# Optimization experiments

Hardware: AMD Instinct MI355X
Metric: run time of the kernel (lower is better)

## Reference

```python
"""Hybrid bidirectional encoder layer (post-norm DeepNorm), applied with shared weights to two request groups.

Inputs:  x_prompt (BATCH, SEQ, D_MODEL), x_sample (DEC_BATCH, DEC_SEQ, D_MODEL), per-layer weights with leading DEPTH axis.
Outputs: (y_prompt (BATCH, SEQ, D_MODEL), y_sample (DEC_BATCH, DEC_SEQ, D_MODEL)).

Per layer:
  proj = x @ w_in, columns partitioned into [diff-attn q | diff-attn k | diff-attn v | win q | win k | win v | gate_a | gate_b]
  branch A: differential attention (8 heads, two softmax maps per head, learned lambda, per-head RMSNorm, ALiBi)
  branch B: windowed GQA (16 q heads / 4 kv heads, |t-s| <= 128, learned per-head sink logit, ALiBi), banded blocks
  mix = (sigmoid(gate_a) * (A @ w_br_a) + sigmoid(gate_b) * (B @ w_br_b)) @ w_out
  x = LayerNorm(alpha * x + mix);  x = LayerNorm(alpha * x + relu(x @ w_ff1 + b_ff1)^2 @ w_ff2 + b_ff2)
"""
import math
import jax, jax.numpy as jnp
from jax import lax
import numpy as np

D_MODEL = 1024
BATCH = 8
SEQ = 8192
DEPTH = 1
DEC_BATCH = 2
DEC_SEQ = 16384

DA_HEADS = 8
DA_HEAD_DIM = 64
DA_Q = DA_HEADS * 2 * DA_HEAD_DIM
DA_K = DA_HEADS * 2 * DA_HEAD_DIM
DA_V = DA_HEADS * 2 * DA_HEAD_DIM
WG_HEADS = 16
WG_KV_HEADS = 4
WG_HEAD_DIM = 64
WG_Q = WG_HEADS * WG_HEAD_DIM
WG_KV = WG_KV_HEADS * WG_HEAD_DIM
WINDOW = 128
BLOCK = 128
N_BRANCH = 2
GATE_COLS = N_BRANCH * D_MODEL
IN_COLS = DA_Q + DA_K + DA_V + WG_Q + 2 * WG_KV + GATE_COLS
IN_SPLITS = (DA_Q, DA_Q + DA_K, DA_Q + DA_K + DA_V, DA_Q + DA_K + DA_V + WG_Q,
             DA_Q + DA_K + DA_V + WG_Q + WG_KV, DA_Q + DA_K + DA_V + WG_Q + 2 * WG_KV)
D_FF = 4 * D_MODEL
DEEPNORM_ALPHA = (2.0 * DEPTH) ** 0.25
DEEPNORM_BETA = (8.0 * DEPTH) ** -0.25
LN_EPS = 1e-5
NEG_BIG = -1e30


def alibi_slopes(n_heads):
    return jnp.asarray(2.0 ** (-8.0 * np.arange(1, n_heads + 1) / n_heads), dtype=jnp.float32)


def layer_norm(x, g, b):
    xf = x.astype(jnp.float32)
    mu = jnp.mean(xf, axis=-1, keepdims=True)
    xc = xf - mu
    var = jnp.mean(xc * xc, axis=-1, keepdims=True)
    return (xc * lax.rsqrt(var + LN_EPS) * g.astype(jnp.float32) + b.astype(jnp.float32)).astype(x.dtype)


def diff_attention(q, k, v, lam, lam_init, subln_g):
    """q, k: (B, S, H, 2, dh); v: (B, S, H, 2*dh). Dense bidirectional, swept in 128-query blocks."""
    B, S, H, _, dh = q.shape
    nb = S // BLOCK
    scale = dh ** -0.5
    slopes = alibi_slopes(H)
    kpos = jnp.arange(S, dtype=jnp.float32)
    qb = q.reshape(B, nb, BLOCK, H, 2, dh).transpose(1, 0, 2, 3, 4, 5)

    def one_block(args):
        i, qi = args
        qpos = (i * BLOCK + jnp.arange(BLOCK)).astype(jnp.float32)
        bias = -slopes[:, None, None] * jnp.abs(qpos[:, None] - kpos[None, :])
        s = jnp.einsum('bqhcd,bkhcd->bchqk', qi, k).astype(jnp.float32) * scale + bias
        p = jax.nn.softmax(s, axis=-1)
        a = p[:, 0] - lam * p[:, 1]
        return jnp.einsum('bhqk,bkhe->bqhe', a.astype(v.dtype), v)

    o = lax.map(one_block, (jnp.arange(nb), qb))
    o = o.transpose(1, 0, 2, 3, 4).reshape(B, S, H, 2 * dh)
    of = o.astype(jnp.float32)
    of = of * lax.rsqrt(jnp.mean(of * of, axis=-1, keepdims=True) + LN_EPS)
    of = of * subln_g.astype(jnp.float32) * (1.0 - lam_init)
    return of.astype(v.dtype).reshape(B, S, H * 2 * dh)


def window_attention(q, k, v, sink):
    """q: (B, S, H, dh); k, v: (B, S, G, dh). Each token attends to |t-s| <= WINDOW, plus a per-head sink logit."""
    B, S, H, dh = q.shape
    G = k.shape[2]
    R = H // G
    nb = S // BLOCK
    scale = dh ** -0.5
    qb = q.reshape(B, nb, BLOCK, G, R, dh)
    pad = ((0, 0), (BLOCK, BLOCK), (0, 0), (0, 0))

    def bands(t):
        tp = jnp.pad(t, pad).reshape(B, nb + 2, BLOCK, G, dh)
        return jnp.concatenate([tp[:, :-2], tp[:, 1:-1], tp[:, 2:]], axis=2)

    kb = bands(k)
    vb = bands(v)
    qi = jnp.arange(BLOCK)
    kj = jnp.arange(3 * BLOCK)
    rel = qi[:, None] - kj[None, :] + BLOCK
    dist = jnp.abs(rel).astype(jnp.float32)
    spos = jnp.arange(nb)[:, None] * BLOCK - BLOCK + kj[None, :]
    valid = (jnp.abs(rel) <= WINDOW)[None] & ((spos >= 0) & (spos < S))[:, None, :]
    slopes = alibi_slopes(H).reshape(G, R)
    s = jnp.einsum('bnqgrd,bnkgd->bngrqk', qb, kb).astype(jnp.float32) * scale
    s = s - slopes[:, :, None, None] * dist
    s = jnp.where(valid[None, :, None, None], s, NEG_BIG)
    sk = sink.astype(jnp.float32).reshape(G, R)[None, None, :, :, None, None]
    m = jnp.maximum(jnp.max(s, axis=-1, keepdims=True), sk)
    e = jnp.exp(s - m)
    p = e / (jnp.sum(e, axis=-1, keepdims=True) + jnp.exp(sk - m))
    o = jnp.einsum('bngrqk,bnkgd->bnqgrd', p.astype(v.dtype), vb)
    return o.reshape(B, S, H * dh)


def encoder_layer(x, l, w_in, b_gate, lam_q1, lam_k1, lam_q2, lam_k2, subln_g, sink_logit,
                  w_br_a, w_br_b, w_out, ln1_g, ln1_b, w_ff1, b_ff1, w_ff2, b_ff2, ln2_g, ln2_b):
    B, S, _ = x.shape
    proj = jnp.einsum('bsd,de->bse', x, w_in)
    da_q, da_k, da_v, wg_q, wg_k, wg_v, g_ab = jnp.split(proj, IN_SPLITS, axis=-1)

    lam_init = 0.8 - 0.6 * math.exp(-0.3 * l)
    lam = (jnp.exp(jnp.sum(lam_q1.astype(jnp.float32) * lam_k1.astype(jnp.float32)))
           - jnp.exp(jnp.sum(lam_q2.astype(jnp.float32) * lam_k2.astype(jnp.float32))) + lam_init)
    o_a = diff_attention(da_q.reshape(B, S, DA_HEADS, 2, DA_HEAD_DIM),
                         da_k.reshape(B, S, DA_HEADS, 2, DA_HEAD_DIM),
                         da_v.reshape(B, S, DA_HEADS, 2 * DA_HEAD_DIM),
                         lam, lam_init, subln_g)

    o_b = window_attention(wg_q.reshape(B, S, WG_HEADS, WG_HEAD_DIM),
                           wg_k.reshape(B, S, WG_KV_HEADS, WG_HEAD_DIM),
                           wg_v.reshape(B, S, WG_KV_HEADS, WG_HEAD_DIM),
                           sink_logit)

    gates = jax.nn.sigmoid(g_ab.astype(jnp.float32) + b_gate.astype(jnp.float32)).astype(x.dtype)
    g_a, g_b = jnp.split(gates, 2, axis=-1)
    merged = g_a * jnp.einsum('bse,ed->bsd', o_a, w_br_a) + g_b * jnp.einsum('bse,ed->bsd', o_b, w_br_b)
    mix = jnp.einsum('bsd,de->bse', merged, w_out)
    x = layer_norm(DEEPNORM_ALPHA * x + mix, ln1_g, ln1_b)

    h = jax.nn.relu(jnp.einsum('bsd,df->bsf', x, w_ff1) + b_ff1)
    f = jnp.einsum('bsf,fd->bsd', h * h, w_ff2) + b_ff2
    return layer_norm(DEEPNORM_ALPHA * x + f, ln2_g, ln2_b)


def setup_inputs(seed: int = 0) -> dict:
    key = jax.random.key(seed)
    ks = jax.random.split(key, 24)
    nrm = jax.random.normal
    f32 = jnp.float32
    col_scale = jnp.concatenate([
        jnp.ones((DA_Q + DA_K,), f32),
        jnp.full((DA_V,), DEEPNORM_BETA, f32),
        jnp.ones((WG_Q + WG_KV,), f32),
        jnp.full((WG_KV,), DEEPNORM_BETA, f32),
        jnp.ones((GATE_COLS,), f32)])
    w_in = nrm(ks[2], (DEPTH, D_MODEL, IN_COLS), f32) * (D_MODEL ** -0.5) * col_scale
    return {
        "x_prompt": nrm(ks[0], (BATCH, SEQ, D_MODEL), f32),
        "x_sample": nrm(ks[1], (DEC_BATCH, DEC_SEQ, D_MODEL), f32),
        "w_in": w_in,
        "b_gate": 0.02 * nrm(ks[3], (DEPTH, GATE_COLS), f32),
        "lam_q1": 0.1 * nrm(ks[4], (DEPTH, DA_HEAD_DIM), f32),
        "lam_k1": 0.1 * nrm(ks[5], (DEPTH, DA_HEAD_DIM), f32),
        "lam_q2": 0.1 * nrm(ks[6], (DEPTH, DA_HEAD_DIM), f32),
        "lam_k2": 0.1 * nrm(ks[7], (DEPTH, DA_HEAD_DIM), f32),
        "subln_g": 1.0 + 0.02 * nrm(ks[8], (DEPTH, 2 * DA_HEAD_DIM), f32),
        "sink_logit": 0.5 * nrm(ks[9], (DEPTH, WG_HEADS), f32),
        "w_br_a": nrm(ks[10], (DEPTH, DA_HEADS * 2 * DA_HEAD_DIM, D_MODEL), f32) * ((DA_HEADS * 2 * DA_HEAD_DIM) ** -0.5) * DEEPNORM_BETA,
        "w_br_b": nrm(ks[11], (DEPTH, WG_Q, D_MODEL), f32) * (WG_Q ** -0.5) * DEEPNORM_BETA,
        "w_out": nrm(ks[12], (DEPTH, D_MODEL, D_MODEL), f32) * (D_MODEL ** -0.5) * DEEPNORM_BETA,
        "ln1_g": 1.0 + 0.02 * nrm(ks[13], (DEPTH, D_MODEL), f32),
        "ln1_b": 0.02 * nrm(ks[14], (DEPTH, D_MODEL), f32),
        "w_ff1": nrm(ks[15], (DEPTH, D_MODEL, D_FF), f32) * (D_MODEL ** -0.5) * DEEPNORM_BETA,
        "b_ff1": 0.02 * nrm(ks[16], (DEPTH, D_FF), f32),
        "w_ff2": nrm(ks[17], (DEPTH, D_FF, D_MODEL), f32) * (D_FF ** -0.5) * DEEPNORM_BETA,
        "b_ff2": 0.02 * nrm(ks[18], (DEPTH, D_MODEL), f32),
        "ln2_g": 1.0 + 0.02 * nrm(ks[19], (DEPTH, D_MODEL), f32),
        "ln2_b": 0.02 * nrm(ks[20], (DEPTH, D_MODEL), f32),
    }


def reference(x_prompt, x_sample, w_in, b_gate, lam_q1, lam_k1, lam_q2, lam_k2, subln_g, sink_logit,
              w_br_a, w_br_b, w_out, ln1_g, ln1_b, w_ff1, b_ff1, w_ff2, b_ff2, ln2_g, ln2_b):
    def run(x):
        for l in range(DEPTH):
            x = encoder_layer(x, l, w_in[l], b_gate[l], lam_q1[l], lam_k1[l], lam_q2[l], lam_k2[l],
                              subln_g[l], sink_logit[l], w_br_a[l], w_br_b[l], w_out[l],
                              ln1_g[l], ln1_b[l], w_ff1[l], b_ff1[l], w_ff2[l], b_ff2[l], ln2_g[l], ln2_b[l])
        return x

    y_prompt = run(x_prompt)
    y_sample = run(x_sample)
    return (y_prompt, y_sample)
```

## Files before the change

kernel.hip:

```cpp
#include <hip/hip_runtime.h>
#include <hip/hip_cooperative_groups.h>
#include <cstdio>
#include <cstdint>
namespace cg = cooperative_groups;

namespace pg8 {
#define PG8_LAS __attribute__((address_space(3)))
typedef unsigned short bf16_t;
typedef short bf16x8 __attribute__((ext_vector_type(8)));
typedef float f32x4 __attribute__((ext_vector_type(4)));
typedef unsigned u32x4 __attribute__((ext_vector_type(4)));
constexpr int BM = 256, BK = 64, HALF = 128, HTB = HALF * BK * 2  , STAGE_BYTES = 8 * HTB, NXCD = 8, WGM = 8;

__host__ __device__ __forceinline__ int lds_byte(int r, int c) { const int st = (r >> 4) * 2 + (c >> 5), rr = r & 15, cc = c & 31, ob = rr * 64 + cc * 2; return st * 1024 + (ob ^ (((ob >> 9) & 1) << 5)); }
__host__ __device__ __forceinline__ void stage_rc(int b, int& R, int& C) { const int st = b / 1024, sb = b % 1024, swz = sb ^ (((sb >> 9) & 1) << 5); R = (st >> 1) * 16 + swz / 64; C = (st & 1) * 32 + (swz % 64) / 2; }
__host__ __device__ __forceinline__ int perm32(int rho) { const int n = rho >> 4, i = rho & 15; return 8 * (i >> 2) + 4 * n + (i & 3); }

struct Unit { int pm, pn; };
struct Gemm { const bf16_t* A; const bf16_t* Bt; int M, N, K, lda, ldb; };

struct StaticOrder {
    int nM, nN, nwg, G, c;
    __host__ __device__ void init(int M, int N, int G_, int c_) { nM = M / BM; nN = N / BM; nwg = nM * nN; G = G_; c = c_; }
    __host__ __device__ bool next(int i, Unit& u) const {
// ... 250 lines not shown
#undef PG8_SB
#undef PG8_STAGE
#undef PG8_LDA
#undef PG8_LDB
#undef PG8_MMA
#undef PG8_WAIT_V
#undef PG8_WAIT_L
#undef PG8_BAR
#undef PG8_SCHED
}
}

namespace att {
#define ATT_LAS __attribute__((address_space(3)))
typedef unsigned short bf16_t;
typedef short bf16x8 __attribute__((ext_vector_type(8)));
typedef short s16x4 __attribute__((ext_vector_type(4)));
typedef float f32x16 __attribute__((ext_vector_type(16)));
typedef unsigned u32x4 __attribute__((ext_vector_type(4)));
typedef unsigned u32x2 __attribute__((ext_vector_type(2)));
typedef ATT_LAS unsigned char* ldsp;
constexpr float LOG2E = 1.4426950408889634f;
constexpr float QSCALE = 0.125f * LOG2E;
constexpr float LN_EPS = 1e-5f;
#define ATT_MFMA(a, b, c) __builtin_amdgcn_mfma_f32_32x32x16_bf16((a), (b), (c), 0, 0, 0)
__device__ __forceinline__ s16x4 vtr(ldsp p) { return __builtin_bit_cast(s16x4, __builtin_amdgcn_ds_read_tr16_b64_v4i16((ATT_LAS s16x4*)p)); }
__device__ __forceinline__ bf16x8 pack_frag(const f32x16& x, int s8) {
    u32x4 p; p.x = pg8::pk_bf16(x[s8], x[s8 + 1]); p.y = pg8::pk_bf16(x[s8 + 2], x[s8 + 3]); p.z = pg8::pk_bf16(x[s8 + 4], x[s8 + 5]); p.w = pg8::pk_bf16(x[s8 + 6], x[s8 + 7]);
    return __builtin_bit_cast(bf16x8, p);
}
__device__ __forceinline__ int voff(int key, int ch  ) { return (ch >> 2) * 4096 + (key >> 4) * 1024 + ((key >> 3) & 1) * 512 + (key & 7) * 64 + (ch & 3) * 16; }

constexpr int DKP = 272;
constexpr int DKBUF = 64 * DKP, DVBUF = 64 * 256, DBUF = DKBUF + DVBUF;
constexpr int DXOFF = 2 * DBUF;
constexpr int D_LDS = DXOFF + 65536;

__device__ __forceinline__ void diff_unit(ldsp lds, const bf16_t* Qp, const bf16_t* Kp, const bf16_t* Vp, bf16_t* Op,
                                          long rowbase, int S, int h, int qblk, float lam, const float* __restrict__ subln_g, const unsigned* stats  ) {
    int tid_ = threadIdx.x; asm volatile("" : "+v"(tid_));
    const int tid = tid_, lane = tid & 63, r = lane & 31, hh = lane >> 5;
    const int wid = __builtin_amdgcn_readfirstlane(tid >> 6), c = wid >> 2, qsub = wid & 3;
    const int q0 = qblk * 128, qpos = q0 + qsub * 32 + r;
    const float nslope2 = -LOG2E * __builtin_amdgcn_exp2f(-(float)(h + 1));
    bf16x8 qf[4];
    { const bf16_t* qptr = Qp + (size_t)(rowbase + qpos) * 1024 + h * 128 + c * 64 + hh * 8;
#pragma unroll
      for (int ks = 0; ks < 4; ++ks) qf[ks] = *(const bf16x8*)(qptr + ks * 16); }
    const int skey = tid >> 4, sch = tid & 15;
    const bf16_t* kg = Kp + (size_t)(rowbase + skey) * 1024 + h * 128 + sch * 8;
    const bf16_t* vg = Vp + (size_t)(rowbase + skey) * 1024 + h * 128 + sch * 8;
    const int NT = S / 64;
    int tlo, thi; bool fast;
    { float b2 = 0.f;
#pragma unroll
      for (int cc = 0; cc < 2; ++cc) { const float qn = __uint_as_float(stats[h * 4 + cc * 2]) + __uint_as_float(stats[h * 4 + cc * 2 + 1]);
          const float kn = __uint_as_float(stats[32 + h * 4 + cc * 2]) + __uint_as_float(stats[32 + h * 4 + cc * 2 + 1]); b2 = fmaxf(b2, qn * kn); }
      const float B = 1.02f * sqrtf(b2); fast = __builtin_amdgcn_readfirstlane((int)(B <= 60.f)) != 0;
      float dcf = (80.f + 2.f * B) / (-nslope2) + 2.f; if (!(dcf < (float)S)) dcf = (float)S;
      const int dc = (int)dcf; const int lo = q0 - dc, hi2 = q0 + 127 + dc;
      tlo = lo <= 0 ? 0 : (lo >> 6); thi = (hi2 >> 6) > NT - 1 ? NT - 1 : (hi2 >> 6);
      tlo = __builtin_amdgcn_readfirstlane(tlo); thi = __builtin_amdgcn_readfirstlane(thi); }
    const int kl0r = skey * DKP + sch * 16, kl1r = (skey + 32) * DKP + sch * 16, vl0r = voff(skey, sch), vl1r = voff(skey + 32, sch);
    float l = 0.f;
    f32x16 o[4];
#pragma unroll
    for (int eb = 0; eb < 4; ++eb)
#pragma unroll
        for (int i = 0; i < 16; ++i) o[eb][i] = 0.f;
    const int kread = r * DKP + c * 128 + hh * 16;
    const int vreadr = (4 * hh + ((lane & 15) >> 2)) * 64 + ((lane >> 4) & 1) * 32 + (lane & 3) * 8;
    if (fast) {
        const float slope2 = -nslope2; const int qw0 = q0 + qsub * 32;
        typedef float f32x2 __attribute__((ext_vector_type(2)));
        constexpr int RK = 0, RV = 65536, RS = 16384;
        const int krow = 4 * wid + (lane >> 4);
        const bf16_t* kgd = Kp + (size_t)(rowbase + krow) * 1024 + h * 128 + (((lane & 15) ^ (krow & 15)) * 8);
        const bf16_t* vgd = Vp + (size_t)(rowbase + 16 * (wid & 3) + (lane >> 2)) * 1024 + h * 128 + ((wid >> 2) * 4 + (lane & 3)) * 8;
#define DF_DMA(g, l) __builtin_amdgcn_global_load_lds((const unsigned*)(g), (ATT_LAS unsigned*)(l), 16, 0, 0)
#define DF_DMAK(tt, slot) do { const bf16_t* g_ = kgd + (size_t)(tt) * 64 * 1024; const ldsp l_ = lds + RK + (slot) * RS + wid * 1024; DF_DMA(g_, l_); DF_DMA(g_ + 32 * 1024, l_ + 8192); } while (0)
#define DF_DMAV(tt, slot) do { const bf16_t* g_ = vgd + (size_t)(tt) * 64 * 1024; const ldsp l_ = lds + RV + (slot) * RS + wid * 1024; DF_DMA(g_, l_); DF_DMA(g_ + 64, l_ + 8192); } while (0)
#define DF_CF(i) ((float)(((i) & 3) + 8 * ((i) >> 2)))
#define DF_INIT(S0, S1, tt) do { const int tb_ = (tt) * 64; const float db_ = (float)(tb_ + 4 * hh - qpos); \
        if (tb_ + 63 < qw0 || tb_ > qw0 + 31) { const float a_ = (tb_ + 63 < qw0) ? slope2 : -slope2, bl_ = a_ * db_;   \
            _Pragma("unroll") for (int i = 0; i < 16; ++i) { S0[i] = __builtin_fmaf(a_, DF_CF(i), bl_); S1[i] = __builtin_fmaf(a_, DF_CF(i) + 32.f, bl_); } } \
        else { _Pragma("unroll") for (int i = 0; i < 16; ++i) { S0[i] = nslope2 * __builtin_fabsf(db_ + DF_CF(i)); S1[i] = nslope2 * __builtin_fabsf(db_ + DF_CF(i) + 32.f); } } } while (0)
#define DF_VLOAD(ARR, vb, eb) do { _Pragma("unroll") for (int kk = 0; kk < 4; ++kk) { const s16x4 lo_ = vtr((vb) + (eb) * 4096 + kk * 1024), hi_ = vtr((vb) + (eb) * 4096 + kk * 1024 + 512); \
        ARR[kk] = __builtin_shufflevector(lo_, hi_, 0, 1, 2, 3, 4, 5, 6, 7); } } while (0)
#define DF_SB() __builtin_amdgcn_sched_barrier(0)
#define DF_CL(tt) ((tt) < thi ? (tt) : thi)
        f32x2 l2 = {0.f, 0.f};
        const int n = thi - tlo + 1;
        int koff[4];
#pragma unroll
        for (int ks = 0; ks < 4; ++ks) koff[ks] = r * 256 + (((c * 8 + 2 * ks + hh) ^ (r & 15)) << 4);
        DF_DMAK(tlo, 0); DF_DMAV(tlo, 3);
        DF_DMAK(DF_CL(tlo + 1), 1); DF_DMAV(tlo, 0);
        DF_DMAK(DF_CL(tlo + 2), 2); DF_DMAV(DF_CL(tlo + 1), 1);
        f32x16 s0, s1; bf16x8 pf[4];
#pragma unroll
        for (int kk = 0; kk < 4; ++kk) pf[kk] = (bf16x8){0, 0, 0, 0, 0, 0, 0, 0};
        for (int j = 0; j < n; ++j) {
            const int T = tlo + j;
            asm volatile("s_waitcnt vmcnt(8)" ::: "memory"); __builtin_amdgcn_s_barrier(); asm volatile("" ::: "memory");
            DF_DMAK(DF_CL(T + 3), (j + 3) & 3); DF_DMAV(DF_CL(T + 2), (j + 2) & 3);
            DF_INIT(s0, s1, T);
            const ldsp kb_ = lds + RK + (j & 3) * RS;
            const ldsp vb_ = lds + RV + ((j + 3) & 3) * RS + vreadr;
            bf16x8 kf[8], vA[4], vB[4];
#pragma unroll
            for (int ks = 0; ks < 4; ++ks) { kf[2 * ks] = *(const ATT_LAS bf16x8*)(kb_ + koff[ks]); kf[2 * ks + 1] = *(const ATT_LAS bf16x8*)(kb_ + koff[ks] + 8192); }
            DF_VLOAD(vA, vb_, 0);
            DF_SB();
#pragma unroll
            for (int ks = 0; ks < 4; ++ks) { s0 = ATT_MFMA(kf[2 * ks], qf[ks], s0); s1 = ATT_MFMA(kf[2 * ks + 1], qf[ks], s1); }
            DF_VLOAD(vB, vb_, 1);
            DF_SB();
#pragma unroll
            for (int kk = 0; kk < 4; ++kk) o[0] = ATT_MFMA(vA[kk], pf[kk], o[0]);
#pragma unroll
            for (int i = 0; i < 8; ++i) s0[i] = __builtin_amdgcn_exp2f(s0[i]);
            DF_VLOAD(vA, vb_, 2);
            DF_SB();
#pragma unroll
            for (int kk = 0; kk < 4; ++kk) o[1] = ATT_MFMA(vB[kk], pf[kk], o[1]);
#pragma unroll
            for (int i = 8; i < 16; ++i) s0[i] = __builtin_amdgcn_exp2f(s0[i]);
            DF_VLOAD(vB, vb_, 3);
            DF_SB();
#pragma unroll
            for (int kk = 0; kk < 4; ++kk) o[2] = ATT_MFMA(vA[kk], pf[kk], o[2]);
#pragma unroll
            for (int i = 0; i < 8; ++i) s1[i] = __builtin_amdgcn_exp2f(s1[i]);
#pragma unroll
            for (int i = 0; i < 8; ++i) l2 += (f32x2){s0[2 * i], s0[2 * i + 1]};
            DF_SB();
#pragma unroll
            for (int kk = 0; kk < 4; ++kk) o[3] = ATT_MFMA(vB[kk], pf[kk], o[3]);
#pragma unroll
            for (int i = 8; i < 16; ++i) s1[i] = __builtin_amdgcn_exp2f(s1[i]);
            DF_SB();
#pragma unroll
            for (int i = 0; i < 8; ++i) l2 += (f32x2){s1[2 * i], s1[2 * i + 1]};
            pf[0] = pack_frag(s0, 0); pf[1] = pack_frag(s0, 8); pf[2] = pack_frag(s1, 0); pf[3] = pack_frag(s1, 8);
        }
        asm volatile("s_waitcnt vmcnt(0)" ::: "memory"); __builtin_amdgcn_s_barrier(); asm volatile("" ::: "memory");
        { const ldsp vb_ = lds + RV + ((n - 1) & 3) * RS + vreadr;
#pragma unroll
          for (int eb = 0; eb < 4; ++eb)
#pragma unroll
              for (int kk = 0; kk < 4; ++kk) { const s16x4 lo_ = vtr(vb_ + eb * 4096 + kk * 1024), hi_ = vtr(vb_ + eb * 4096 + kk * 1024 + 512);
                  o[eb] = ATT_MFMA(__builtin_shufflevector(lo_, hi_, 0, 1, 2, 3, 4, 5, 6, 7), pf[kk], o[eb]); } }
        l = l2.x + l2.y;
        __syncthreads();
#undef DF_DMA
#undef DF_DMAK
#undef DF_DMAV
#undef DF_CF
#undef DF_INIT
#undef DF_VLOAD
#undef DF_SB
#undef DF_CL
    } else {
    u32x4 sk0, sk1, sv0, sv1;
    const int kl0 = kl0r, kl1 = kl1r, vl0 = DKBUF + vl0r, vl1 = DKBUF + vl1r, vread = DKBUF + vreadr;
    float m = -1e30f;
    { const size_t go = (size_t)tlo * 64 * 1024;
      sk0 = *(const u32x4*)(kg + go); sk1 = *(const u32x4*)(kg + go + 32 * 1024); sv0 = *(const u32x4*)(vg + go); sv1 = *(const u32x4*)(vg + go + 32 * 1024); }
    *(ATT_LAS u32x4*)(lds + kl0) = sk0; *(ATT_LAS u32x4*)(lds + kl1) = sk1; *(ATT_LAS u32x4*)(lds + vl0) = sv0; *(ATT_LAS u32x4*)(lds + vl1) = sv1;
    __syncthreads();
    for (int t = tlo; t <= thi; ++t) {
        const int bsel = (t - tlo) & 1;
        const ldsp cur = lds + bsel * DBUF;
        const bool more = (t < thi);
        if (more) { const size_t go = (size_t)(t + 1) * 64 * 1024;
            sk0 = *(const u32x4*)(kg + go); sk1 = *(const u32x4*)(kg + go + 32 * 1024); sv0 = *(const u32x4*)(vg + go); sv1 = *(const u32x4*)(vg + go + 32 * 1024); }
        f32x16 s0, s1;
#pragma unroll
        for (int i = 0; i < 16; ++i) { s0[i] = 0.f; s1[i] = 0.f; }
#pragma unroll
        for (int ks = 0; ks < 4; ++ks) {
            const bf16x8 k0 = *(const ATT_LAS bf16x8*)(cur + kread + ks * 32);
            const bf16x8 k1 = *(const ATT_LAS bf16x8*)(cur + kread + 32 * DKP + ks * 32);
            s0 = ATT_MFMA(k0, qf[ks], s0); s1 = ATT_MFMA(k1, qf[ks], s1);
        }
        const float dbase = (float)(t * 64 + 4 * hh - qpos);
        float mx = -1e30f;
#pragma unroll
        for (int i = 0; i < 16; ++i) { const float d0 = dbase + (float)((i & 3) + 8 * (i >> 2));
            s0[i] = __builtin_fmaf(nslope2, __builtin_fabsf(d0), s0[i]); s1[i] = __builtin_fmaf(nslope2, __builtin_fabsf(d0 + 32.f), s1[i]);
            mx = fmaxf(mx, fmaxf(s0[i], s1[i])); }
        mx = fmaxf(mx, __shfl_xor(mx, 32));
        if (__any(mx > m)) { const float mn = fmaxf(m, mx), al = __builtin_amdgcn_exp2f(m - mn); m = mn; l *= al;
#pragma unroll
            for (int eb = 0; eb < 4; ++eb) o[eb] *= al; }
        float rs = 0.f;
#pragma unroll
        for (int i = 0; i < 16; ++i) { s0[i] = __builtin_amdgcn_exp2f(s0[i] - m); s1[i] = __builtin_amdgcn_exp2f(s1[i] - m); rs += s0[i] + s1[i]; }
        l += rs;
        bf16x8 pf[4]; pf[0] = pack_frag(s0, 0); pf[1] = pack_frag(s0, 8); pf[2] = pack_frag(s1, 0); pf[3] = pack_frag(s1, 8);
#pragma unroll
        for (int eb = 0; eb < 4; ++eb)
#pragma unroll
            for (int kk = 0; kk < 4; ++kk) {
                const s16x4 lo = vtr(cur + vread + eb * 4096 + kk * 1024), hi = vtr(cur + vread + eb * 4096 + kk * 1024 + 512);
                const bf16x8 vf = __builtin_shufflevector(lo, hi, 0, 1, 2, 3, 4, 5, 6, 7);
                o[eb] = ATT_MFMA(vf, pf[kk], o[eb]);
            }
        if (more) { const ldsp nx = lds + (bsel ^ 1) * DBUF;
            *(ATT_LAS u32x4*)(nx + kl0) = sk0; *(ATT_LAS u32x4*)(nx + kl1) = sk1; *(ATT_LAS u32x4*)(nx + vl0) = sv0; *(ATT_LAS u32x4*)(nx + vl1) = sv1; }
        __syncthreads();
    }
    }
    l += __shfl_xor(l, 32);
    const float inv = 1.f / l;
    ATT_LAS float* X = (ATT_LAS float*)(lds + DXOFF) + qsub * 4096 + lane;
    if (c == 1) {
#pragma unroll
        for (int eb = 0; eb < 4; ++eb)
#pragma unroll
            for (int i = 0; i < 16; ++i) X[(eb * 16 + i) * 64] = o[eb][i] * inv;
    }
    __syncthreads();
    if (c == 0) {
        float ss = 0.f;
#pragma unroll
        for (int eb = 0; eb < 4; ++eb)
#pragma unroll
            for (int i = 0; i < 16; ++i) { const float v = o[eb][i] * inv - lam * X[(eb * 16 + i) * 64]; o[eb][i] = v; ss += v * v; }
        ss += __shfl_xor(ss, 32);
        const float rn = 0.8f * __builtin_amdgcn_rsqf(ss * (1.f / 128.f) + LN_EPS);
        bf16_t* orow = Op + (size_t)(rowbase + qpos) * 1024 + h * 128 + 4 * hh;
#pragma unroll
        for (int eb = 0; eb < 4; ++eb)
#pragma unroll
            for (int g4 = 0; g4 < 4; ++g4) { const int e0 = eb * 32 + 8 * g4;
                const float4 gv = *(const float4*)(subln_g + e0 + 4 * hh);
                u32x2 w; w.x = pg8::pk_bf16(o[eb][4 * g4] * rn * gv.x, o[eb][4 * g4 + 1] * rn * gv.y); w.y = pg8::pk_bf16(o[eb][4 * g4 + 2] * rn * gv.z, o[eb][4 * g4 + 3] * rn * gv.w);
                *(u32x2*)(orow + e0) = w; }
    }
    __syncthreads();
}

constexpr int WKP = 144;
constexpr int WKBUF = 64 * WKP, WVBUF = 64 * 128, WBUF = WKBUF + WVBUF;

__device__ __forceinline__ void win_unit(ldsp lds, const bf16_t* Qp, const bf16_t* Kp, const bf16_t* Vp, bf16_t* Op,
                                         long rowbase, int S, int hq, int qblk, const float* __restrict__ sink) {
    int tid_ = threadIdx.x; asm volatile("" : "+v"(tid_));
    const int tid = tid_, lane = tid & 63, r = lane & 31, hh = lane >> 5;
    const int wid = __builtin_amdgcn_readfirstlane(tid >> 6), g = hq >> 2;
    const int q0 = qblk * 256, qw0 = q0 + wid * 32, qpos = qw0 + r;
    const float nslope2 = -LOG2E * __builtin_amdgcn_exp2f(-0.5f * (float)(hq + 1));
    bf16x8 qf[4];
    { const bf16_t* qptr = Qp + (size_t)(rowbase + qpos) * 1024 + hq * 64 + hh * 8;
#pragma unroll
      for (int ks = 0; ks < 4; ++ks) qf[ks] = *(const bf16x8*)(qptr + ks * 16); }
    const int skey = tid >> 3, sch = tid & 7;
    const bf16_t* kg = Kp + (size_t)(rowbase + skey) * 256 + g * 64 + sch * 8;
    const bf16_t* vg = Vp + (size_t)(rowbase + skey) * 256 + g * 64 + sch * 8;
    const int kl = skey * WKP + sch * 16, vl = WKBUF + voff(skey, sch);
    const int NT = S / 64;
    int tlo = q0 / 64 - 2; if (tlo < 0) tlo = 0;
    int thi = q0 / 64 + 5; if (thi > NT - 1) thi = NT - 1;
    u32x4 sk, sv;
    sk = *(const u32x4*)(kg + (size_t)tlo * 64 * 256); sv = *(const u32x4*)(vg + (size_t)tlo * 64 * 256);
    *(ATT_LAS u32x4*)(lds + kl) = sk; *(ATT_LAS u32x4*)(lds + vl) = sv;
    __syncthreads();
    float m = -1e30f, l = 0.f;
    f32x16 o[2];
#pragma unroll
    for (int eb = 0; eb < 2; ++eb)
#pragma unroll
        for (int i = 0; i < 16; ++i) o[eb][i] = 0.f;
    const int kread = r * WKP + hh * 16;
    const int vread = WKBUF + (4 * hh + ((lane & 15) >> 2)) * 64 + ((lane >> 4) & 1) * 32 + (lane & 3) * 8;
    for (int t = tlo; t <= thi; ++t) {
        const int b = (t - tlo) & 1;
        const ldsp cur = lds + b * WBUF;
        const bool more = (t < thi);
        if (more) { const size_t go = (size_t)(t + 1) * 64 * 256; sk = *(const u32x4*)(kg + go); sv = *(const u32x4*)(vg + go); }
        const bool active = (t * 64 + 63 >= qw0 - 128) && (t * 64 <= qw0 + 31 + 128);
        if (active) {
            f32x16 s0, s1;
#pragma unroll
            for (int i = 0; i < 16; ++i) { s0[i] = 0.f; s1[i] = 0.f; }
#pragma unroll
            for (int ks = 0; ks < 4; ++ks) {
                const bf16x8 k0 = *(const ATT_LAS bf16x8*)(cur + kread + ks * 32);
                const bf16x8 k1 = *(const ATT_LAS bf16x8*)(cur + kread + 32 * WKP + ks * 32);
                s0 = ATT_MFMA(k0, qf[ks], s0); s1 = ATT_MFMA(k1, qf[ks], s1);
            }
            const float dbase = (float)(t * 64 + 4 * hh - qpos);
            float mx = -INFINITY;
#pragma unroll
            for (int i = 0; i < 16; ++i) { const float d0 = __builtin_fabsf(dbase + (float)((i & 3) + 8 * (i >> 2))), d1 = __builtin_fabsf(dbase + (float)(32 + (i & 3) + 8 * (i >> 2)));
                s0[i] = d0 <= 128.f ? __builtin_fmaf(nslope2, d0, s0[i]) : -INFINITY; s1[i] = d1 <= 128.f ? __builtin_fmaf(nslope2, d1, s1[i]) : -INFINITY;
                mx = fmaxf(mx, fmaxf(s0[i], s1[i])); }
            mx = fmaxf(mx, __shfl_xor(mx, 32));
            if (__any(mx > m)) { const float mn = fmaxf(m, mx), al = __builtin_amdgcn_exp2f(m - mn); m = mn; l *= al;
#pragma unroll
                for (int eb = 0; eb < 2; ++eb) o[eb] *= al; }
            float rs = 0.f;
#pragma unroll
            for (int i = 0; i < 16; ++i) { s0[i] = __builtin_amdgcn_exp2f(s0[i] - m); s1[i] = __builtin_amdgcn_exp2f(s1[i] - m); rs += s0[i] + s1[i]; }
            l += rs;
            bf16x8 pf[4]; pf[0] = pack_frag(s0, 0); pf[1] = pack_frag(s0, 8); pf[2] = pack_frag(s1, 0); pf[3] = pack_frag(s1, 8);
#pragma unroll
            for (int eb = 0; eb < 2; ++eb)
#pragma unroll
                for (int kk = 0; kk < 4; ++kk) {
                    const s16x4 lo = vtr(cur + vread + eb * 4096 + kk * 1024), hi = vtr(cur + vread + eb * 4096 + kk * 1024 + 512);
                    const bf16x8 vf = __builtin_shufflevector(lo, hi, 0, 1, 2, 3, 4, 5, 6, 7);
                    o[eb] = ATT_MFMA(vf, pf[kk], o[eb]);
                }
        }
        if (more) { const ldsp nx = lds + (b ^ 1) * WBUF; *(ATT_LAS u32x4*)(nx + kl) = sk; *(ATT_LAS u32x4*)(nx + vl) = sv; }
        __syncthreads();
    }
    l += __shfl_xor(l, 32);
    const float sk2 = sink[hq] * LOG2E, mf = fmaxf(m, sk2), sc = __builtin_amdgcn_exp2f(m - mf);
    const float inv = sc / (l * sc + __builtin_amdgcn_exp2f(sk2 - mf));
    bf16_t* orow = Op + (size_t)(rowbase + qpos) * 1024 + hq * 64 + 4 * hh;
#pragma unroll
    for (int eb = 0; eb < 2; ++eb)
#pragma unroll
        for (int g4 = 0; g4 < 4; ++g4) { const int e0 = eb * 32 + 8 * g4;
            u32x2 w; w.x = pg8::pk_bf16(o[eb][4 * g4] * inv, o[eb][4 * g4 + 1] * inv); w.y = pg8::pk_bf16(o[eb][4 * g4 + 2] * inv, o[eb][4 * g4 + 3] * inv);
            *(u32x2*)(orow + e0) = w; }
}
}

#define LAS __attribute__((address_space(3)))
typedef unsigned short bf16;
typedef unsigned v4u __attribute__((ext_vector_type(4)));
typedef float f32x4 __attribute__((ext_vector_type(4)));
constexpr int NWAVES = 8;
constexpr int T_P = 8 * 8192, T_S = 2 * 16384, T_ALL = T_P + T_S;
constexpr int DM = 1024, DFF = 4096, IN_COLS = 6656, QKV_COLS = 4608, GATE_COLS = 2048;
constexpr float DN_ALPHA = 1.189207115002721f;
constexpr float LN_EPS = 1e-5f;
constexpr int LDS_BYTES = 147456;
static_assert(att::D_LDS <= LDS_BYTES && pg8::STAGE_BYTES <= LDS_BYTES, "LDS map");
constexpr size_t WS_WIN = 0;
constexpr size_t WS_WBRA = WS_WIN + (size_t)IN_COLS * DM * 2;
constexpr size_t WS_WBRB = WS_WBRA + (size_t)DM * DM * 2;
constexpr size_t WS_WOUT = WS_WBRB + (size_t)DM * DM * 2;
// ... 42 lines not shown
        for (int j = 0; j < 4; ++j) { v[j] = v[j] - mean; s2 += (v[j].x * v[j].x + v[j].y * v[j].y) + (v[j].z * v[j].z + v[j].w * v[j].w); }
        const float rstd = 1.f / sqrtf(wave_sum(s2) * (1.f / DM) + LN_EPS);
#pragma unroll
        for (int j = 0; j < 4; ++j) { const f32x4 y = v[j] * rstd * gv[j] + bv[j]; zr[64 * j] = y;
            if (WITH_BF16) { unsigned long long* o8 = (unsigned long long*)(Zb + (size_t)m * DM) + lane;
                o8[64 * j] = (unsigned long long)pk2(y.x, y.y) | ((unsigned long long)pk2(y.z, y.w) << 32); } }
    }
}

struct Args { const float* in[21]; float* out; unsigned char* ws; };

__global__ void __launch_bounds__(NWAVES * 64) fwd_megakernel(Args a) {
    extern __shared__ __attribute__((aligned(16))) unsigned char lds_raw[];
    cg::grid_group grid = cg::this_grid();
    LAS unsigned char* lds = (LAS unsigned char*)lds_raw;
    const int tid = threadIdx.x, lane = tid & 63, wave = __builtin_amdgcn_readfirstlane(tid >> 6);
    const int G = gridDim.x, bx = blockIdx.x;
    const int vcu = (G % 8 == 0) ? (bx % 8) * (G / 8) + bx / 8 : bx;
    const int gw = vcu * NWAVES + wave, NGW = G * NWAVES;
    unsigned char* ws = a.ws;
    bf16* WinT = (bf16*)(ws + WS_WIN); bf16* WbraT = (bf16*)(ws + WS_WBRA); bf16* WbrbT = (bf16*)(ws + WS_WBRB); bf16* WoutT = (bf16*)(ws + WS_WOUT);
    bf16* Wff1T = (bf16*)(ws + WS_WFF1); bf16* Wff2T = (bf16*)(ws + WS_WFF2);
    bf16* PA = (bf16*)(ws + WS_PA); bf16* PB = (bf16*)(ws + WS_PB); bf16* PC = (bf16*)(ws + WS_PC); bf16* PD = (bf16*)(ws + WS_PD);
    bf16* PE = (bf16*)(ws + WS_PE); bf16* PF = (bf16*)(ws + WS_PF);
    bf16* GM = PB;
    bf16* HB = PA;
    bf16* X1B = (bf16*)(ws + WS_TAIL);
    bf16* XB = (bf16*)a.out;
    float* OUT = a.out;

    unsigned* ctl = (unsigned*)(ws + WS_CTL);
    {
        if (bx == 0) for (int i = tid; i < 2048; i += NWAVES * 64) ctl[i] = 0u;
        LAS float* scr = (LAS float*)(lds + wave * 16384);
        constexpr int I_IN = (DM / 64) * (IN_COLS / 32), I_SQ = (DM / 64) * (DM / 32), I_F1 = (DM / 64) * (DFF / 32), I_F2 = (DFF / 64) * (DM / 32);
        constexpr int NITEMS = I_IN + 3 * I_SQ + I_F1 + I_F2;
        for (int it = gw; it < NITEMS; it += NGW) {
            int r = it;
            if (r < I_IN) { p0_transpose_item(a.in[2], DM, IN_COLS, WinT, scr, r, lane); continue; } r -= I_IN;
            if (r < I_SQ) { p0_transpose_item(a.in[10], DM, DM, WbraT, scr, r, lane); continue; } r -= I_SQ;
            if (r < I_SQ) { p0_transpose_item(a.in[11], DM, DM, WbrbT, scr, r, lane); continue; } r -= I_SQ;
            if (r < I_SQ) { p0_transpose_item(a.in[12], DM, DM, WoutT, scr, r, lane); continue; } r -= I_SQ;
            if (r < I_F1) { p0_transpose_item(a.in[15], DM, DFF, Wff1T, scr, r, lane); continue; } r -= I_F1;
            p0_transpose_item(a.in[17], DFF, DM, Wff2T, scr, r, lane);
        }
        const size_t n8 = (size_t)T_ALL * DM / 8, np8 = (size_t)T_P * DM / 8;
        for (size_t i = (size_t)vcu * (NWAVES * 64) + tid; i < n8; i += (size_t)G * (NWAVES * 64)) {
            const float* src = i < np8 ? a.in[0] + i * 8 : a.in[1] + (i - np8) * 8;
            const f32x4 v0 = *(const f32x4*)src, v1 = *(const f32x4*)(src + 4);
            v4u o; o.x = pk2(v0.x, v0.y); o.y = pk2(v0.z, v0.w); o.z = pk2(v1.x, v1.y); o.w = pk2(v1.z, v1.w);
            *(v4u*)(XB + i * 8) = o;
        }
    }
    grid.sync();

    {
        pg8::Gemm g{XB, WinT, T_ALL, QKV_COLS, DM, DM, DM}; pg8::StaticOrder S; S.init(T_ALL, QKV_COLS, G, bx);
        pg8::EpiQKV E{PA, PB, PC, PD, PE, PF, att::QSCALE, ctl};
        pg8::gemm_phase<pg8::EpiQKV, pg8::StaticOrder, true, true>(lds, g, S, E);
    }
    grid.sync();

    {
        float s1 = 0.f, s2 = 0.f;
        for (int i = 0; i < 64; ++i) { s1 += a.in[4][i] * a.in[5][i]; s2 += a.in[6][i] * a.in[7][i]; }
        const float lam = __expf(s1) - __expf(s2) + 0.2f;
        volatile LAS int* bcast = (volatile LAS int*)(lds + LDS_CTL);
        for (int qi = 0; qi < 8; ++qi) {
            const int x = (bx + qi) & 7;
            for (;;) {
                if (tid == 0) bcast[0] = (int)atomicAdd(ctl + 1024 + 64 * x, 1u);
                __syncthreads();
                const int i = __builtin_amdgcn_readfirstlane(bcast[0]);
                __syncthreads();
                if (i >= 768) break;
                const int si = i >> 5, w = i & 31, gi = si / 3, j = si - 3 * gi, h = 7 - gi, cs = (x + h) & 7;
                if (j == 0) { const int b = cs >> 2, part = cs & 3;
                    att::diff_unit(lds, PA, PB, PC, PA, (long)T_P + (long)b * 16384, 16384, h, part * 32 + w, lam, a.in[8], ctl + (8 + b) * 64); }
                else { const int cp = cs + 8 * (j - 1), b = cp >> 1, part = cp & 1;
                    att::diff_unit(lds, PA, PB, PC, PA, (long)b * 8192, 8192, h, part * 32 + w, lam, a.in[8], ctl + b * 64); }
            }
        }
        for (int it = vcu; it < 6144; it += G) {
            if (it < 4096) { const int b = it / (16 * 32), hq = (it / 32) % 16, qb = it % 32;
                att::win_unit(lds, PD, PE, PF, PD, (long)b * 8192, 8192, hq, qb, a.in[9]); }
            else { const int i2 = it - 4096; const int b = i2 / (16 * 64), hq = (i2 / 64) % 16, qb = i2 % 64;
                att::win_unit(lds, PD, PE, PF, PD, (long)T_P + (long)b * 16384, 16384, hq, qb, a.in[9]); }
        }
    }
    grid.sync();

    {
        pg8::Gemm g{XB, WinT + (size_t)QKV_COLS * DM, T_ALL, GATE_COLS, DM, DM, DM}; pg8::StaticOrder S; S.init(T_ALL, GATE_COLS, G, bx);
        pg8::EpiGate E{GM, a.in[3]};
        pg8::gemm_phase<pg8::EpiGate, pg8::StaticOrder, true, true>(lds, g, S, E);
    }
    grid.sync();

    {
        pg8::Gemm g{PA, WbraT, T_ALL, DM, DM, DM, DM}; pg8::StaticOrder S; S.init(T_ALL, DM, G, bx);
        pg8::EpiBranch<false> E{GM};
        pg8::gemm_phase<pg8::EpiBranch<false>, pg8::StaticOrder, true, true>(lds, g, S, E);
    }
    __syncthreads();
    {
        pg8::Gemm g{PD, WbrbT, T_ALL, DM, DM, DM, DM}; pg8::StaticOrder S; S.init(T_ALL, DM, G, bx);
        pg8::EpiBranch<true> E{GM};
        pg8::gemm_phase<pg8::EpiBranch<true>, pg8::StaticOrder, true, true>(lds, g, S, E);
    }
    grid.sync();

    {
        pg8::Gemm g{GM, WoutT, T_ALL, DM, DM, 2048, DM}; pg8::StaticOrder S; S.init(T_ALL, DM, G, bx);
        pg8::EpiRes E{a.in[0], a.in[1], T_P, OUT, nullptr, DN_ALPHA};
        pg8::gemm_phase<pg8::EpiRes, pg8::StaticOrder, true, true>(lds, g, S, E);
    }
    grid.sync();

    ln_rows<true>(OUT, X1B, a.in[13], a.in[14], gw, NGW, lane);
    grid.sync();

    {
        pg8::Gemm g{X1B, Wff1T, T_ALL, DFF, DM, DM, DM}; pg8::StaticOrder S; S.init(T_ALL, DFF, G, bx);
        pg8::EpiFF1 E{HB, a.in[16]};
        pg8::gemm_phase<pg8::EpiFF1, pg8::StaticOrder, true, true>(lds, g, S, E);
    }
    grid.sync();

    {
        pg8::Gemm g{HB, Wff2T, T_ALL, DM, DFF, DFF, DFF}; pg8::StaticOrder S; S.init(T_ALL, DM, G, bx);
        pg8::EpiRes E{OUT, OUT, 1 << 30, OUT, a.in[18], DN_ALPHA};
        pg8::gemm_phase<pg8::EpiRes, pg8::StaticOrder, true, true>(lds, g, S, E);
    }
    grid.sync();

    ln_rows<false>(OUT, nullptr, a.in[19], a.in[20], gw, NGW, lane);
}

extern "C" void kernel_launch(void* const* d_in, const int* in_sizes, int n_in, void* d_out, int out_size, void* d_ws, size_t ws_size, hipStream_t stream) {
    static int grid = 0;
    if (grid == 0) {
        if (n_in != 21 || out_size != T_ALL * DM || ws_size < WS_END) { fprintf(stderr, "kernel_launch: unexpected shapes (n_in %d, out %d, ws %zu < %zu)\n", n_in, out_size, ws_size, (size_t)WS_END); grid = -1; return; }
        int dev = 0, cus = 0, per_cu = 0;
        (void)hipGetDevice(&dev);
        (void)hipDeviceGetAttribute(&cus, hipDeviceAttributeMultiprocessorCount, dev);
        (void)hipFuncSetAttribute((const void*)fwd_megakernel, hipFuncAttributeMaxDynamicSharedMemorySize, LDS_BYTES);
        if (hipOccupancyMaxActiveBlocksPerMultiprocessor(&per_cu, (const void*)fwd_megakernel, NWAVES * 64, LDS_BYTES) != hipSuccess || per_cu < 1) per_cu = 1;
        (void)hipGetLastError();
        if (cus <= 0) cus = 256;
        grid = cus * per_cu;
    }
    if (grid < 0) return;
    Args a{};
    for (int i = 0; i < 21; ++i) a.in[i] = (const float*)d_in[i];
    a.out = (float*)d_out; a.ws = (unsigned char*)d_ws;
    void* args[] = {&a};
    hipError_t e = hipLaunchCooperativeKernel((const void*)fwd_megakernel, dim3(grid), dim3(NWAVES * 64), args, LDS_BYTES, stream);
    if (e != hipSuccess) fprintf(stderr, "cooperative launch failed: %s (grid %d)\n", hipGetErrorString(e), grid);
}
```

Before: 8.068 ms.

## Software-pipeline diff-attention softmax across tiles and regroup window units by KV group

The differential-attention fast loop is unrolled by two with double-buffered score registers. The exp2 and packing of one tile now overlap the QK MFMAs of the next, with sched_group_barrier interleaving of MFMA, DS and VALU work, and an extra masked tile when the count is odd. The windowed GQA unit is remapped so one workgroup processes the four q heads of a KV group over 64 queries, shrinking the key tile span so shared K/V tiles are reused across heads. This adds register pressure and an odd-tail padding tile that relies on -inf masking.

Result: no change. 7.918 ms (-1.9%).

```diff
diff --git a/kernel.hip b/kernel.hip
--- a/kernel.hip
+++ b/kernel.hip
@@ -356,7 +356,7 @@
 #define DF_DMAV(tt, slot) do { const bf16_t* g_ = vgd + (size_t)(tt) * 64 * 1024; const ldsp l_ = lds + RV + (slot) * RS + wid * 1024; DF_DMA(g_, l_); DF_DMA(g_ + 64, l_ + 8192); } while (0)
 #define DF_CF(i) ((float)(((i) & 3) + 8 * ((i) >> 2)))
 #define DF_INIT(S0, S1, tt) do { const int tb_ = (tt) * 64; const float db_ = (float)(tb_ + 4 * hh - qpos); \
-        if (tb_ + 63 < qw0 || tb_ > qw0 + 31) { const float a_ = (tb_ + 63 < qw0) ? slope2 : -slope2, bl_ = a_ * db_;   \
+        if (tb_ + 63 < qw0 || tb_ > qw0 + 31) { const float a_ = (tb_ + 63 < qw0) ? slope2 : -slope2, bl_ = (tt) > thi ? -INFINITY : a_ * db_;   \
             _Pragma("unroll") for (int i = 0; i < 16; ++i) { S0[i] = __builtin_fmaf(a_, DF_CF(i), bl_); S1[i] = __builtin_fmaf(a_, DF_CF(i) + 32.f, bl_); } } \
         else { _Pragma("unroll") for (int i = 0; i < 16; ++i) { S0[i] = nslope2 * __builtin_fabsf(db_ + DF_CF(i)); S1[i] = nslope2 * __builtin_fabsf(db_ + DF_CF(i) + 32.f); } } } while (0)
 #define DF_VLOAD(ARR, vb, eb) do { _Pragma("unroll") for (int kk = 0; kk < 4; ++kk) { const s16x4 lo_ = vtr((vb) + (eb) * 4096 + kk * 1024), hi_ = vtr((vb) + (eb) * 4096 + kk * 1024 + 512); \
@@ -371,55 +371,66 @@
         DF_DMAK(tlo, 0); DF_DMAV(tlo, 3);
         DF_DMAK(DF_CL(tlo + 1), 1); DF_DMAV(tlo, 0);
         DF_DMAK(DF_CL(tlo + 2), 2); DF_DMAV(DF_CL(tlo + 1), 1);
-        f32x16 s0, s1; bf16x8 pf[4];
-#pragma unroll
-        for (int kk = 0; kk < 4; ++kk) pf[kk] = (bf16x8){0, 0, 0, 0, 0, 0, 0, 0};
-        for (int j = 0; j < n; ++j) {
-            const int T = tlo + j;
-            asm volatile("s_waitcnt vmcnt(8)" ::: "memory"); __builtin_amdgcn_s_barrier(); asm volatile("" ::: "memory");
-            DF_DMAK(DF_CL(T + 3), (j + 3) & 3); DF_DMAV(DF_CL(T + 2), (j + 2) & 3);
-            DF_INIT(s0, s1, T);
-            const ldsp kb_ = lds + RK + (j & 3) * RS;
-            const ldsp vb_ = lds + RV + ((j + 3) & 3) * RS + vreadr;
-            bf16x8 kf[8], vA[4], vB[4];
-#pragma unroll
-            for (int ks = 0; ks < 4; ++ks) { kf[2 * ks] = *(const ATT_LAS bf16x8*)(kb_ + koff[ks]); kf[2 * ks + 1] = *(const ATT_LAS bf16x8*)(kb_ + koff[ks] + 8192); }
-            DF_VLOAD(vA, vb_, 0);
-            DF_SB();
-#pragma unroll
-            for (int ks = 0; ks < 4; ++ks) { s0 = ATT_MFMA(kf[2 * ks], qf[ks], s0); s1 = ATT_MFMA(kf[2 * ks + 1], qf[ks], s1); }
-            DF_VLOAD(vB, vb_, 1);
-            DF_SB();
-#pragma unroll
-            for (int kk = 0; kk < 4; ++kk) o[0] = ATT_MFMA(vA[kk], pf[kk], o[0]);
-#pragma unroll
-            for (int i = 0; i < 8; ++i) s0[i] = __builtin_amdgcn_exp2f(s0[i]);
-            DF_VLOAD(vA, vb_, 2);
-            DF_SB();
-#pragma unroll
-            for (int kk = 0; kk < 4; ++kk) o[1] = ATT_MFMA(vB[kk], pf[kk], o[1]);
-#pragma unroll
-            for (int i = 8; i < 16; ++i) s0[i] = __builtin_amdgcn_exp2f(s0[i]);
-            DF_VLOAD(vB, vb_, 3);
-            DF_SB();
-#pragma unroll
-            for (int kk = 0; kk < 4; ++kk) o[2] = ATT_MFMA(vA[kk], pf[kk], o[2]);
-#pragma unroll
-            for (int i = 0; i < 8; ++i) s1[i] = __builtin_amdgcn_exp2f(s1[i]);
-#pragma unroll
-            for (int i = 0; i < 8; ++i) l2 += (f32x2){s0[2 * i], s0[2 * i + 1]};
-            DF_SB();
-#pragma unroll
-            for (int kk = 0; kk < 4; ++kk) o[3] = ATT_MFMA(vB[kk], pf[kk], o[3]);
-#pragma unroll
-            for (int i = 8; i < 16; ++i) s1[i] = __builtin_amdgcn_exp2f(s1[i]);
-            DF_SB();
-#pragma unroll
-            for (int i = 0; i < 8; ++i) l2 += (f32x2){s1[2 * i], s1[2 * i + 1]};
-            pf[0] = pack_frag(s0, 0); pf[1] = pack_frag(s0, 8); pf[2] = pack_frag(s1, 0); pf[3] = pack_frag(s1, 8);
+        f32x16 sa0, sa1, sb0, sb1; bf16x8 pf[4];
+#pragma unroll
+        for (int i = 0; i < 16; ++i) { sa0[i] = 0.f; sa1[i] = 0.f; }
+        const int n2 = n + (n & 1);
+#define DF_SGB(mask, cnt) __builtin_amdgcn_sched_group_barrier((mask), (cnt), 0)
+#define DF_PIN(x) asm volatile("" : "+v"(x))
+#define DF_STEP(SO0, SO1, SN0, SN1, jj) do { \
+            const int T_ = tlo + (jj); \
+              \
+            asm volatile("s_waitcnt vmcnt(8)" ::: "memory"); __builtin_amdgcn_s_barrier(); asm volatile("" ::: "memory"); \
+            DF_DMAK(DF_CL(T_ + 3), ((jj) + 3) & 3); DF_DMAV(DF_CL(T_ + 2), ((jj) + 2) & 3); \
+            DF_INIT(SN0, SN1, T_); \
+            const ldsp kb_ = lds + RK + ((jj) & 3) * RS; \
+            const ldsp vb_ = lds + RV + (((jj) + 3) & 3) * RS + vreadr; \
+            bf16x8 kf[8], vA[4], vB[4]; \
+            _Pragma("unroll") for (int ks = 0; ks < 4; ++ks) { kf[2 * ks] = *(const ATT_LAS bf16x8*)(kb_ + koff[ks]); kf[2 * ks + 1] = *(const ATT_LAS bf16x8*)(kb_ + koff[ks] + 8192); } \
+            DF_VLOAD(vA, vb_, 0); \
+            DF_SB(); \
+              \
+            _Pragma("unroll") for (int ks = 0; ks < 4; ++ks) { SN0 = ATT_MFMA(kf[2 * ks], qf[ks], SN0); SN1 = ATT_MFMA(kf[2 * ks + 1], qf[ks], SN1); } \
+            _Pragma("unroll") for (int i = 0; i < 8; ++i) { l2 += (f32x2){SO0[2 * i], SO0[2 * i + 1]}; l2 += (f32x2){SO1[2 * i], SO1[2 * i + 1]}; } \
+            pf[0] = pack_frag(SO0, 0); pf[1] = pack_frag(SO0, 8); pf[2] = pack_frag(SO1, 0); pf[3] = pack_frag(SO1, 8); \
+            DF_VLOAD(vB, vb_, 1); \
+            _Pragma("unroll") for (int g_ = 0; g_ < 8; ++g_) { DF_SGB(0x008, 1); DF_SGB(0x100, 1); DF_SGB(0x002, 4); } \
+            DF_SB(); \
+              \
+            _Pragma("unroll") for (int kk = 0; kk < 4; ++kk) o[0] = ATT_MFMA(vA[kk], pf[kk], o[0]); \
+            _Pragma("unroll") for (int i = 0; i < 8; ++i) SN0[i] = __builtin_amdgcn_exp2f(SN0[i]); \
+            DF_VLOAD(vA, vb_, 2); \
+            _Pragma("unroll") for (int g_ = 0; g_ < 4; ++g_) { DF_SGB(0x008, 1); DF_SGB(0x400, 2); DF_SGB(0x100, 2); } \
+            DF_PIN(SN0); DF_SB(); \
+              \
+            _Pragma("unroll") for (int kk = 0; kk < 4; ++kk) o[1] = ATT_MFMA(vB[kk], pf[kk], o[1]); \
+            _Pragma("unroll") for (int i = 8; i < 16; ++i) SN0[i] = __builtin_amdgcn_exp2f(SN0[i]); \
+            DF_VLOAD(vB, vb_, 3); \
+            _Pragma("unroll") for (int g_ = 0; g_ < 4; ++g_) { DF_SGB(0x008, 1); DF_SGB(0x400, 2); DF_SGB(0x100, 2); } \
+            DF_PIN(SN0); DF_SB(); \
+              \
+            _Pragma("unroll") for (int kk = 0; kk < 4; ++kk) o[2] = ATT_MFMA(vA[kk], pf[kk], o[2]); \
+            _Pragma("unroll") for (int i = 0; i < 8; ++i) SN1[i] = __builtin_amdgcn_exp2f(SN1[i]); \
+            _Pragma("unroll") for (int g_ = 0; g_ < 4; ++g_) { DF_SGB(0x008, 1); DF_SGB(0x400, 2); } \
+            DF_PIN(SN1); DF_SB(); \
+              \
+            _Pragma("unroll") for (int kk = 0; kk < 4; ++kk) o[3] = ATT_MFMA(vB[kk], pf[kk], o[3]); \
+            _Pragma("unroll") for (int i = 8; i < 16; ++i) SN1[i] = __builtin_amdgcn_exp2f(SN1[i]); \
+            _Pragma("unroll") for (int g_ = 0; g_ < 4; ++g_) { DF_SGB(0x008, 1); DF_SGB(0x400, 2); } \
+            DF_PIN(SN1); DF_SB(); \
+        } while (0)
+        for (int j = 0; j < n2; j += 2) {
+            DF_STEP(sa0, sa1, sb0, sb1, j);
+            DF_STEP(sb0, sb1, sa0, sa1, j + 1);
         }
+#undef DF_STEP
+#undef DF_SGB
+#undef DF_PIN
         asm volatile("s_waitcnt vmcnt(0)" ::: "memory"); __builtin_amdgcn_s_barrier(); asm volatile("" ::: "memory");
-        { const ldsp vb_ = lds + RV + ((n - 1) & 3) * RS + vreadr;
+#pragma unroll
+        for (int i = 0; i < 8; ++i) { l2 += (f32x2){sa0[2 * i], sa0[2 * i + 1]}; l2 += (f32x2){sa1[2 * i], sa1[2 * i + 1]}; }
+        pf[0] = pack_frag(sa0, 0); pf[1] = pack_frag(sa0, 8); pf[2] = pack_frag(sa1, 0); pf[3] = pack_frag(sa1, 8);
+        { const ldsp vb_ = lds + RV + ((n2 - 1) & 3) * RS + vreadr;
 #pragma unroll
           for (int eb = 0; eb < 4; ++eb)
 #pragma unroll
@@ -520,11 +531,11 @@
 constexpr int WKBUF = 64 * WKP, WVBUF = 64 * 128, WBUF = WKBUF + WVBUF;
 
 __device__ __forceinline__ void win_unit(ldsp lds, const bf16_t* Qp, const bf16_t* Kp, const bf16_t* Vp, bf16_t* Op,
-                                         long rowbase, int S, int hq, int qblk, const float* __restrict__ sink) {
+                                         long rowbase, int S, int g, int qblk, const float* __restrict__ sink) {
     int tid_ = threadIdx.x; asm volatile("" : "+v"(tid_));
     const int tid = tid_, lane = tid & 63, r = lane & 31, hh = lane >> 5;
-    const int wid = __builtin_amdgcn_readfirstlane(tid >> 6), g = hq >> 2;
-    const int q0 = qblk * 256, qw0 = q0 + wid * 32, qpos = qw0 + r;
+    const int wid = __builtin_amdgcn_readfirstlane(tid >> 6), hq = g * 4 + (wid & 3);
+    const int q0 = qblk * 64, qw0 = q0 + (wid >> 2) * 32, qpos = qw0 + r;
     const float nslope2 = -LOG2E * __builtin_amdgcn_exp2f(-0.5f * (float)(hq + 1));
     bf16x8 qf[4];
     { const bf16_t* qptr = Qp + (size_t)(rowbase + qpos) * 1024 + hq * 64 + hh * 8;
@@ -536,7 +547,7 @@
     const int kl = skey * WKP + sch * 16, vl = WKBUF + voff(skey, sch);
     const int NT = S / 64;
     int tlo = q0 / 64 - 2; if (tlo < 0) tlo = 0;
-    int thi = q0 / 64 + 5; if (thi > NT - 1) thi = NT - 1;
+    int thi = q0 / 64 + 2; if (thi > NT - 1) thi = NT - 1;
     u32x4 sk, sv;
     sk = *(const u32x4*)(kg + (size_t)tlo * 64 * 256); sv = *(const u32x4*)(vg + (size_t)tlo * 64 * 256);
     *(ATT_LAS u32x4*)(lds + kl) = sk; *(ATT_LAS u32x4*)(lds + vl) = sv;
@@ -745,10 +756,10 @@
             }
         }
         for (int it = vcu; it < 6144; it += G) {
-            if (it < 4096) { const int b = it / (16 * 32), hq = (it / 32) % 16, qb = it % 32;
-                att::win_unit(lds, PD, PE, PF, PD, (long)b * 8192, 8192, hq, qb, a.in[9]); }
-            else { const int i2 = it - 4096; const int b = i2 / (16 * 64), hq = (i2 / 64) % 16, qb = i2 % 64;
-                att::win_unit(lds, PD, PE, PF, PD, (long)T_P + (long)b * 16384, 16384, hq, qb, a.in[9]); }
+            if (it < 4096) { const int b = it / (4 * 128), g = (it / 128) % 4, qb = it % 128;
+                att::win_unit(lds, PD, PE, PF, PD, (long)b * 8192, 8192, g, qb, a.in[9]); }
+            else { const int i2 = it - 4096; const int b = i2 / (4 * 256), g = (i2 / 256) % 4, qb = i2 % 256;
+                att::win_unit(lds, PD, PE, PF, PD, (long)T_P + (long)b * 16384, 16384, g, qb, a.in[9]); }
         }
     }
     grid.sync();
```
